# Kernel optimization log

Measured on AMD Instinct MI355X. Metric: run time of the kernel, lower is better.

## Reference

```python
"""Hybrid decoder block with parallel head groups: an S5 diagonal state-space group and a gated DeltaNet group.

Inputs:
  x : (BATCH, SEQ, D_MODEL) float32 residual stream
  p : (DEPTH, BATCH, SEQ, PLE_DIM) float32 per-layer input embeddings
  plus all learned parameters (stacked over DEPTH).
Output:
  (BATCH, SEQ, D_MODEL) float32, after the final RMSNorm.

Per layer: h += W_out [S5(u_s) * silu(z_s) ; GDN(q,k,v) * silu(z_d)] with all branch inputs taken
from one combined input projection of RMSNorm(h); then h += sigmoid(h W_g) * RMSNorm(p[i] W_p).
"""
import math
import jax, jax.numpy as jnp
from jax import lax

D_MODEL = 1024
BATCH = 16
SEQ = 2048
DEPTH = 1

D_MIX = D_MODEL
D_SSM = D_MIX // 2
D_DN = D_MIX - D_SSM
SSM_GROUP = 16
SSM_GROUPS = D_SSM // SSM_GROUP
SSM_STATE = 64
DN_HEAD_DIM = 128
DN_HEADS = D_DN // DN_HEAD_DIM
DN_CONV = 4
DN_CHUNK = 64
PLE_DIM = 256
NORM_EPS = 1e-6

SPLIT_1 = D_SSM
SPLIT_2 = SPLIT_1 + D_SSM
SPLIT_3 = SPLIT_2 + D_DN
SPLIT_4 = SPLIT_3 + D_DN
SPLIT_5 = SPLIT_4 + D_DN
SPLIT_6 = SPLIT_5 + D_DN
SPLIT_7 = SPLIT_6 + DN_HEADS
D_IN_PROJ = SPLIT_7 + DN_HEADS


def rms_norm(x, g):
    xf = x.astype(jnp.float32)
    y = xf * lax.rsqrt(jnp.mean(xf * xf, axis=-1, keepdims=True) + NORM_EPS)
    return (y * g.astype(jnp.float32)).astype(x.dtype)


def l2_normalize(x):
    return x * lax.rsqrt(jnp.sum(x * x, axis=-1, keepdims=True) + NORM_EPS)


def _complex_linear_combine(earlier, later):
    a1r, a1i, b1r, b1i = earlier
    a2r, a2i, b2r, b2i = later
    ar = a2r * a1r - a2i * a1i
    ai = a2r * a1i + a2i * a1r
    br = a2r * b1r - a2i * b1i + b2r
    bi = a2r * b1i + a2i * b1r + b2i
    return (ar, ai, br, bi)


def s5_branch(u, A_re, A_im, B_re, B_im, C_re, C_im, D, log_dt, w_glu, b_glu):
    """S5 MIMO diagonal SSM per group of 16 channels, ZOH discretisation, then GELU + GLU.
    u: (B, L, D_SSM) -> (B, L, D_SSM) float32"""
    f32 = jnp.float32
    bsz, L, _ = u.shape
    uf = u.astype(f32)
    ug = uf.reshape(bsz, L, SSM_GROUPS, SSM_GROUP)
    dt = jnp.exp(log_dt.astype(f32))[:, None]
    lr = A_re.astype(f32)
    li = A_im.astype(f32)
    mag = jnp.exp(lr * dt)
    ang = li * dt
    ab_r = mag * jnp.cos(ang)
    ab_i = mag * jnp.sin(ang)
    den = lr * lr + li * li
    nr = ab_r - 1.0
    ni = ab_i
    cr = (nr * lr + ni * li) / den
    ci = (ni * lr - nr * li) / den
    Br = B_re.astype(f32)
    Bi = B_im.astype(f32)
    bb_r = cr[..., None] * Br - ci[..., None] * Bi
    bb_i = cr[..., None] * Bi + ci[..., None] * Br
    bu_r = jnp.einsum('gph,blgh->blgp', bb_r, ug)
    bu_i = jnp.einsum('gph,blgh->blgp', bb_i, ug)
    a_r = jnp.broadcast_to(ab_r, (1, L) + ab_r.shape)
    a_i = jnp.broadcast_to(ab_i, (1, L) + ab_i.shape)
    _, _, s_r, s_i = lax.associative_scan(_complex_linear_combine, (a_r, a_i, bu_r, bu_i), axis=1)
    y = (jnp.einsum('ghp,blgp->blgh', C_re.astype(f32), s_r)
         - jnp.einsum('ghp,blgp->blgh', C_im.astype(f32), s_i))
    y = y.reshape(bsz, L, D_SSM) + D.astype(f32) * uf
    y = jax.nn.gelu(y)
    y = y * jax.nn.sigmoid(y @ w_glu.astype(f32) + b_glu.astype(f32))
    return y


def causal_depthwise_conv(x, w):
    K, C = w.shape
    return lax.conv_general_dilated(x, w[:, None, :], window_strides=(1,), padding=((K - 1, 0),),
                                    dimension_numbers=('NWC', 'WIO', 'NWC'), feature_group_count=C)


def chunk_gated_delta_rule(q, k, v, g, beta):
    """q,k: (B,L,H,Dk) (q pre-scaled), v: (B,L,H,Dv), g: log decay (B,L,H), beta: (B,L,H).
    Recurrence S_t = exp(g_t) S_{t-1} (I - beta_t k_t k_t^T) + beta_t k_t v_t^T, o_t = S_t^T q_t."""
    f32 = jnp.float32
    bsz, L, H, Dk = q.shape
    Dv = v.shape[-1]
    C = DN_CHUNK
    N = L // C

    def to_chunks(t):
        return t.reshape(bsz, N, C, H, -1).transpose(0, 1, 3, 2, 4)

    q, k, v = to_chunks(q), to_chunks(k), to_chunks(v)
    g = g.reshape(bsz, N, C, H).transpose(0, 1, 3, 2)
    beta = beta.reshape(bsz, N, C, H).transpose(0, 1, 3, 2)
    g = jnp.cumsum(g, axis=-1)
    causal = jnp.tril(jnp.ones((C, C), dtype=bool))
    strict = jnp.tril(jnp.ones((C, C), dtype=bool), k=-1)
    diff = g[..., :, None] - g[..., None, :]
    decay = jnp.where(causal, jnp.exp(jnp.where(causal, diff, 0.0)), 0.0)
    k_beta = k * beta[..., None]
    v_beta = v * beta[..., None]
    lower = jnp.where(strict, jnp.einsum('bnhid,bnhjd->bnhij', k_beta, k) * decay, 0.0)
    tri = lower + jnp.eye(C, dtype=f32)
    rhs = jnp.concatenate([v_beta, k_beta * jnp.exp(g)[..., None]], axis=-1)
    sol = lax.linalg.triangular_solve(tri, rhs, left_side=True, lower=True, unit_diagonal=True)
    u = sol[..., :Dv]
    w = sol[..., Dv:]
    attn_intra = jnp.where(causal, jnp.einsum('bnhid,bnhjd->bnhij', q, k) * decay, 0.0)

    def step(S, inp):
        q_c, k_c, u_c, w_c, g_c, a_c = inp
        v_new = u_c - jnp.einsum('bhck,bhkv->bhcv', w_c, S)
        o = (jnp.einsum('bhck,bhkv->bhcv', q_c * jnp.exp(g_c)[..., None], S)
             + jnp.einsum('bhij,bhjv->bhiv', a_c, v_new))
        g_last = g_c[..., -1]
        k_dec = k_c * jnp.exp(g_last[..., None] - g_c)[..., None]
        S = S * jnp.exp(g_last)[..., None, None] + jnp.einsum('bhck,bhcv->bhkv', k_dec, v_new)
        return S, o

    xs = tuple(jnp.moveaxis(t, 1, 0) for t in (q, k, u, w, g, attn_intra))
    S0 = jnp.zeros((bsz, H, Dk, Dv), dtype=f32)
    _, o = lax.scan(step, S0, xs)
    o = jnp.moveaxis(o, 0, 1).transpose(0, 1, 3, 2, 4).reshape(bsz, L, H, Dv)
    return o


def gated_deltanet_branch(q, k, v, z, b_raw, a_raw, conv_w, A_log, dt_bias, norm_g):
    """Gated DeltaNet head group. q,k,v,z: (B,L,D_DN); b_raw,a_raw: (B,L,DN_HEADS) -> (B,L,D_DN)"""
    f32 = jnp.float32
    bsz, L, _ = q.shape
    qkv = jnp.concatenate([q, k, v], axis=-1).astype(f32)
    qkv = jax.nn.silu(causal_depthwise_conv(qkv, conv_w.astype(f32)))
    q, k, v = jnp.split(qkv, [D_DN, 2 * D_DN], axis=-1)
    q = l2_normalize(q.reshape(bsz, L, DN_HEADS, DN_HEAD_DIM)) * (DN_HEAD_DIM ** -0.5)
    k = l2_normalize(k.reshape(bsz, L, DN_HEADS, DN_HEAD_DIM))
    v = v.reshape(bsz, L, DN_HEADS, DN_HEAD_DIM)
    beta = jax.nn.sigmoid(b_raw.astype(f32))
    g = -jnp.exp(A_log.astype(f32)) * jax.nn.softplus(a_raw.astype(f32) + dt_bias.astype(f32))
    o = chunk_gated_delta_rule(q, k, v, g, beta)
    zf = z.astype(f32).reshape(bsz, L, DN_HEADS, DN_HEAD_DIM)
    o = rms_norm(o, norm_g) * jax.nn.silu(zf)
    return o.reshape(bsz, L, D_DN)


def setup_inputs(seed: int = 0) -> dict:
    key = jax.random.key(seed)
    ks = jax.random.split(key, 24)
    f32 = jnp.float32
    nrm = lambda k, s, sc: jax.random.normal(k, s, f32) * sc
    x = jax.random.normal(ks[0], (BATCH, SEQ, D_MODEL), f32)
    p = jax.random.normal(ks[1], (DEPTH, BATCH, SEQ, PLE_DIM), f32)
    norm_mix_g = 1.0 + nrm(ks[2], (DEPTH, D_MODEL), 0.02)
    w_in = nrm(ks[3], (DEPTH, D_MODEL, D_IN_PROJ), D_MODEL ** -0.5)
    n_idx = jnp.arange(SSM_STATE, dtype=f32)
    ssm_A_re = -0.5 + nrm(ks[4], (DEPTH, SSM_GROUPS, SSM_STATE), 0.01)
    ssm_A_im = math.pi * n_idx + nrm(ks[5], (DEPTH, SSM_GROUPS, SSM_STATE), 0.01)
    ssm_B_re = nrm(ks[6], (DEPTH, SSM_GROUPS, SSM_STATE, SSM_GROUP), (2 * SSM_GROUP) ** -0.5)
    ssm_B_im = nrm(ks[7], (DEPTH, SSM_GROUPS, SSM_STATE, SSM_GROUP), (2 * SSM_GROUP) ** -0.5)
    ssm_C_re = nrm(ks[8], (DEPTH, SSM_GROUPS, SSM_GROUP, SSM_STATE), SSM_STATE ** -0.5)
    ssm_C_im = nrm(ks[9], (DEPTH, SSM_GROUPS, SSM_GROUP, SSM_STATE), SSM_STATE ** -0.5)
    ssm_D = nrm(ks[10], (DEPTH, D_SSM), 1.0)
    ssm_log_dt = jax.random.uniform(ks[11], (DEPTH, SSM_GROUPS), f32, math.log(1e-3), math.log(1e-1))
    ssm_w_glu = nrm(ks[12], (DEPTH, D_SSM, D_SSM), D_SSM ** -0.5)
    ssm_b_glu = nrm(ks[13], (DEPTH, D_SSM), 0.01)
    dn_conv_w = nrm(ks[14], (DEPTH, DN_CONV, 3 * D_DN), DN_CONV ** -0.5)
    dn_A_log = jnp.log(jax.random.uniform(ks[15], (DEPTH, DN_HEADS), f32, 1.0, 16.0))
    dt0 = jnp.exp(jax.random.uniform(ks[16], (DEPTH, DN_HEADS), f32, math.log(1e-3), math.log(1e-1)))
    dn_dt_bias = dt0 + jnp.log(-jnp.expm1(-dt0))
    dn_norm_g = 1.0 + nrm(ks[17], (DEPTH, DN_HEAD_DIM), 0.02)
    w_out = nrm(ks[18], (DEPTH, D_MIX, D_MODEL), D_MIX ** -0.5)
    w_ple_proj = nrm(ks[19], (DEPTH, PLE_DIM, D_MODEL), PLE_DIM ** -0.5)
    ple_norm_g = 1.0 + nrm(ks[20], (DEPTH, D_MODEL), 0.02)
    w_ple_gate = nrm(ks[21], (DEPTH, D_MODEL, D_MODEL), D_MODEL ** -0.5)
    final_norm_g = 1.0 + nrm(ks[22], (D_MODEL,), 0.02)
    return {"x": x, "p": p, "norm_mix_g": norm_mix_g, "w_in": w_in,
            "ssm_A_re": ssm_A_re, "ssm_A_im": ssm_A_im, "ssm_B_re": ssm_B_re, "ssm_B_im": ssm_B_im,
            "ssm_C_re": ssm_C_re, "ssm_C_im": ssm_C_im, "ssm_D": ssm_D, "ssm_log_dt": ssm_log_dt,
            "ssm_w_glu": ssm_w_glu, "ssm_b_glu": ssm_b_glu,
            "dn_conv_w": dn_conv_w, "dn_A_log": dn_A_log, "dn_dt_bias": dn_dt_bias, "dn_norm_g": dn_norm_g,
            "w_out": w_out, "w_ple_proj": w_ple_proj, "ple_norm_g": ple_norm_g, "w_ple_gate": w_ple_gate,
            "final_norm_g": final_norm_g}


def reference(x, p, norm_mix_g, w_in, ssm_A_re, ssm_A_im, ssm_B_re, ssm_B_im, ssm_C_re, ssm_C_im,
              ssm_D, ssm_log_dt, ssm_w_glu, ssm_b_glu, dn_conv_w, dn_A_log, dn_dt_bias, dn_norm_g,
              w_out, w_ple_proj, ple_norm_g, w_ple_gate, final_norm_g):
    h = x
    for i in range(DEPTH):
        a = rms_norm(h, norm_mix_g[i])
        proj = a @ w_in[i]
        u_s, z_s, q, k, v, z_d, b_raw, a_raw = jnp.split(
            proj, [SPLIT_1, SPLIT_2, SPLIT_3, SPLIT_4, SPLIT_5, SPLIT_6, SPLIT_7], axis=-1)
        y_s = s5_branch(u_s, ssm_A_re[i], ssm_A_im[i], ssm_B_re[i], ssm_B_im[i], ssm_C_re[i],
                        ssm_C_im[i], ssm_D[i], ssm_log_dt[i], ssm_w_glu[i], ssm_b_glu[i])
        y_s = y_s * jax.nn.silu(z_s.astype(jnp.float32))
        y_d = gated_deltanet_branch(q, k, v, z_d, b_raw, a_raw, dn_conv_w[i], dn_A_log[i],
                                    dn_dt_bias[i], dn_norm_g[i])
        mix = jnp.concatenate([y_s, y_d], axis=-1).astype(h.dtype) @ w_out[i]
        h = h + mix
        e = rms_norm(p[i] @ w_ple_proj[i], ple_norm_g[i])
        h = h + jax.nn.sigmoid(h @ w_ple_gate[i]) * e
    return rms_norm(h, final_norm_g)
```

## Files before the change

kernel.hip:

```cpp
#include <hip/hip_runtime.h>
#include <hip/hip_cooperative_groups.h>
#include <cstdio>
namespace cg = cooperative_groups;

#ifndef REP0
#define REP0 1
#endif
#ifndef REP1
#define REP1 1
#endif
#ifndef REP2
#define REP2 1
#endif
#ifndef REP3
#define REP3 1
#endif
#ifndef REP4
#define REP4 1
#endif
#ifndef MULTI_LAUNCH
#define MULTI_LAUNCH 0
#endif

typedef _Float16 h16;
typedef __attribute__((ext_vector_type(8))) _Float16 h16x8;
typedef __attribute__((ext_vector_type(4))) _Float16 h16x4;
typedef __attribute__((ext_vector_type(4))) float f32x4;
typedef __attribute__((ext_vector_type(2))) float v2f;

#define MFMA(a, b, c) __builtin_amdgcn_mfma_f32_16x16x32_f16((a), (b), (c), 0, 0, 0)

constexpr int T_TOK = 32768;
constexpr int SEQ = 2048;
constexpr int NPH = 8;
constexpr int LDP = 3072;
constexpr int SMEM_BYTES = 72704;

constexpr size_t SZ_WIN = (size_t)3200 * 1024 * 2;
constexpr size_t SZ_WGLU = (size_t)512 * 512 * 2;
constexpr size_t SZ_WOUT = (size_t)1024 * 1024 * 2;
constexpr size_t SZ_WPP = (size_t)1024 * 256 * 2;
constexpr size_t SZ_WGATE = (size_t)1024 * 1024 * 2;
constexpr size_t OFF_WIN = 0;
constexpr size_t OFF_WGLU = OFF_WIN + SZ_WIN;
constexpr size_t OFF_WOUT = OFF_WGLU + SZ_WGLU;
constexpr size_t OFF_WPP = OFF_WOUT + SZ_WOUT;
constexpr size_t OFF_WGATE = OFF_WPP + SZ_WPP;
constexpr size_t OFF_PB = OFF_WGATE + SZ_WGATE;
constexpr size_t OFF_PROJ = OFF_PB + (size_t)T_TOK * 256 * 2;
constexpr size_t OFF_AB = OFF_PROJ + (size_t)T_TOK * LDP * 2;
constexpr size_t OFF_KTAB = OFF_AB + (size_t)T_TOK * 8 * 4;
constexpr size_t OFF_ETAB = OFF_KTAB + (size_t)32 * 33 * 256 * 2;
constexpr size_t OFF_FTAB = OFF_ETAB + (size_t)32 * 128 * 512 * 2;
constexpr size_t OFF_ALPOW = OFF_FTAB + (size_t)32 * 512 * 128 * 2;
constexpr size_t OFF_DL = OFF_ALPOW + (size_t)32 * 64 * 2 * 4;
constexpr size_t OFF_EPART = OFF_DL + (size_t)2048 * 4;
constexpr size_t OFF_OPART = OFF_EPART + (size_t)T_TOK * 16 * 4;
constexpr size_t OFF_MIXIN = OFF_OPART + (size_t)T_TOK * 16 * 4;
constexpr size_t OFF_WP = OFF_MIXIN + (size_t)T_TOK * 1024 * 2;
constexpr size_t OFF_QGP = OFF_WP + (size_t)2048 * 64 * 128 * 2;
constexpr size_t OFF_KDT = OFF_QGP + (size_t)2048 * 64 * 128 * 2;
constexpr size_t OFF_UT = OFF_KDT + (size_t)2048 * 128 * 64 * 2;
constexpr size_t OFF_ATP = OFF_UT + (size_t)2048 * 128 * 64 * 2;
constexpr size_t OFF_EH = OFF_ATP + (size_t)2048 * 64 * 64 * 2;
constexpr size_t OFF_BAR = OFF_EH + (size_t)T_TOK * 1024 * 2;
constexpr size_t WS_END = OFF_BAR + 16384;
constexpr size_t OFF_CTR = OFF_BAR + 15360;
constexpr size_t OUT_OFF_A0 = 0;
constexpr size_t OUT_OFF_SF = 0;
constexpr size_t OUT_OFF_YPRE = (size_t)T_TOK * 1024 * 2;
constexpr size_t OUT_OFF_ZT = OUT_OFF_YPRE + (size_t)T_TOK * 512 * 2;

struct Params {
  const float* in[23];
  float* out;
  unsigned char* ws;
  int ph_lo, ph_hi;
};

enum { I_X = 0, I_P, I_NMG, I_WIN, I_ARE, I_AIM, I_BRE, I_BIM, I_CRE, I_CIM, I_D, I_LOGDT, I_WGLU, I_BGLU,
       I_CONVW, I_ALOG, I_DTB, I_DNG, I_WOUT, I_WPP, I_PLEG, I_WGATE, I_FING };

__device__ __forceinline__ float wave_sum(float v) {
#pragma unroll
  for (int o = 32; o > 0; o >>= 1) v += __shfl_xor(v, o);
  return v;
}
__device__ __forceinline__ float sum16(float v) {
  v += __shfl_xor(v, 1); v += __shfl_xor(v, 2); v += __shfl_xor(v, 4); v += __shfl_xor(v, 8);
  return v;
}
__device__ __forceinline__ float sigmoidf_(float x) { return __builtin_amdgcn_rcpf(1.f + __expf(-x)); }
__device__ __forceinline__ float siluf_(float x) { return x * __builtin_amdgcn_rcpf(1.f + __expf(-x)); }
__device__ __forceinline__ float gelu_tanh(float y) {
  float z = 0.7978845608028654f * (y + 0.044715f * y * y * y);
  return y * __builtin_amdgcn_rcpf(1.f + __expf(-2.f * z));
}
__device__ __forceinline__ h16x8 pack8(f32x4 lo, f32x4 hi) {
  h16x8 r;
  r[0] = (h16)lo[0]; r[1] = (h16)lo[1]; r[2] = (h16)lo[2]; r[3] = (h16)lo[3];
  r[4] = (h16)hi[0]; r[5] = (h16)hi[1]; r[6] = (h16)hi[2]; r[7] = (h16)hi[3];
  return r;
}
__device__ __forceinline__ int perm_pos(int n) { return (n & ~31) + (((n & 15) >> 2) << 3) + (((n >> 4) & 1) << 2) + (n & 3); }
__device__ __forceinline__ int perm_inv(int pos) {
  int q5 = pos & 31, qq = q5 >> 3, jj = q5 & 7;
  return (pos & ~31) + (jj < 4 ? 4 * qq + jj : 16 + 4 * qq + (jj - 4));
}

__device__ void transpose_w(const float* __restrict__ W, int K, int N, int Npad, h16* __restrict__ WT, int t, float* tile) {
  const int ntn = Npad / 64;
  const int kt = t / ntn, nt = t % ntn, k0 = kt * 64, n0 = nt * 64;
  const int tx = threadIdx.x & 63, ty = threadIdx.x >> 6;
  for (int r = 0; r < 16; ++r) {
    int k = ty * 16 + r, n = n0 + tx;
    tile[k * 65 + tx] = (n < N) ? W[(size_t)(k0 + k) * N + n] : 0.f;
  }
  __syncthreads();
  for (int r = 0; r < 16; ++r) {
    int n = ty * 16 + r;
    WT[(size_t)(n0 + n) * K + k0 + tx] = (h16)tile[tx * 65 + n];
  }
  __syncthreads();
}

__device__ void ssm_table_item(const Params& p, int g, int d, float* lds) {
  float2* sAp = (float2*)lds;
  float2* sW = sAp + 64;
  const int tid = threadIdx.x;
  h16* KTAB = (h16*)(p.ws + OFF_KTAB);
  h16* ETAB = (h16*)(p.ws + OFF_ETAB);
  h16* FTAB = (h16*)(p.ws + OFF_FTAB);
  float* ALPOW = (float*)(p.ws + OFF_ALPOW);
  float* sBr = lds + 256; float* sBi = sBr + 1024; float* sCr = sBi + 1024; float* sCi = sCr + 16 * 65;
  {
    const float4 vbr = ((const float4*)(p.in[I_BRE] + g * 1024))[tid], vbi = ((const float4*)(p.in[I_BIM] + g * 1024))[tid];
    const float4 vcr = ((const float4*)(p.in[I_CRE] + g * 1024))[tid], vci = ((const float4*)(p.in[I_CIM] + g * 1024))[tid];
    *(float4*)(sBr + tid * 4) = vbr; *(float4*)(sBi + tid * 4) = vbi;
    const int ch = (tid * 4) >> 6, cp = (tid * 4) & 63;
    sCr[ch * 65 + cp] = vcr.x; sCr[ch * 65 + cp + 1] = vcr.y; sCr[ch * 65 + cp + 2] = vcr.z; sCr[ch * 65 + cp + 3] = vcr.w;
    sCi[ch * 65 + cp] = vci.x; sCi[ch * 65 + cp + 1] = vci.y; sCi[ch * 65 + cp + 2] = vci.z; sCi[ch * 65 + cp + 3] = vci.w;
  }
  if (tid < 64) {
    const int pp = tid;
    float lr = p.in[I_ARE][g * 64 + pp], li = p.in[I_AIM][g * 64 + pp], dt = expf(p.in[I_LOGDT][g]);
    float mag = expf(lr * dt), ang = li * dt;
    float abr = mag * cosf(ang), abi = mag * sinf(ang);
// ... 19 lines not shown
        acc += cr * wbr - ci * wbi;
      }
      if (d == 0 && h == hp) acc += p.in[I_D][g * 16 + h];
      KTAB[(size_t)(g * 33 + d + 1) * 256 + h * 16 + hp] = (h16)acc;
      if (d == 0) KTAB[(size_t)(g * 33) * 256 + tid] = (h16)0.f;
    }
    {
      const int i = 31 - d;
#pragma unroll
      for (int r = 0; r < 4; ++r) {
        int idx = tid + 256 * r, pp = idx >> 4, hp = idx & 15;
        float2 W = sW[pp];
        float br = sBr[pp * 16 + hp], bi = sBi[pp * 16 + hp];
        float wbr = W.x * br - W.y * bi, wbi = W.x * bi + W.y * br;
        ETAB[((size_t)g * 128 + pp) * 512 + i * 16 + hp] = (h16)wbr;
        ETAB[((size_t)g * 128 + 64 + pp) * 512 + i * 16 + hp] = (h16)wbi;
      }
    }
  }
  if (d >= 1) {
    const int j = d - 1;
#pragma unroll
    for (int r = 0; r < 4; ++r) {
      int idx = tid + 256 * r, h = idx >> 6, pp = idx & 63;
      float2 Ap = sAp[pp];
      float cr = sCr[h * 65 + pp], ci = sCi[h * 65 + pp];
      float re = cr * Ap.x - ci * Ap.y, im = cr * Ap.y + ci * Ap.x;
      FTAB[((size_t)g * 512 + j * 16 + h) * 128 + pp] = (h16)re;
      FTAB[((size_t)g * 512 + j * 16 + h) * 128 + 64 + pp] = (h16)(-im);
    }
  }
  __syncthreads();
}

__device__ void phase0(const Params& p, unsigned char* smem) {
  const int bid = blockIdx.x, nb = gridDim.x, tid = threadIdx.x, wid = tid >> 6, lane = tid & 63;
  float* tile = (float*)smem;
  for (int t = bid; t < 1440; t += nb) {
    if (t < 800) transpose_w(p.in[I_WIN], 1024, 3080, 3200, (h16*)(p.ws + OFF_WIN), t, tile);
    else if (t < 864) transpose_w(p.in[I_WGLU], 512, 512, 512, (h16*)(p.ws + OFF_WGLU), t - 800, tile);
    else if (t < 1120) transpose_w(p.in[I_WOUT], 1024, 1024, 1024, (h16*)(p.ws + OFF_WOUT), t - 864, tile);
    else if (t < 1184) transpose_w(p.in[I_WPP], 256, 1024, 1024, (h16*)(p.ws + OFF_WPP), t - 1120, tile);
    else transpose_w(p.in[I_WGATE], 1024, 1024, 1024, (h16*)(p.ws + OFF_WGATE), t - 1184, tile);
  }
  for (int it = bid; it < 32 * 33; it += nb) ssm_table_item(p, it / 33, it % 33, (float*)smem);
  {
    h16* A0 = (h16*)((unsigned char*)p.out + OUT_OFF_A0);
    const float* x = p.in[I_X];
    const float4* g4 = (const float4*)p.in[I_NMG];
    for (int row = bid * 4 + wid; row < T_TOK; row += nb * 4) {
      const float4* xr = (const float4*)(x + (size_t)row * 1024);
      float4 v[4];
      float ss = 0.f;
#pragma unroll
      for (int i = 0; i < 4; ++i) {
        v[i] = xr[lane + i * 64];
        ss += v[i].x * v[i].x + v[i].y * v[i].y + v[i].z * v[i].z + v[i].w * v[i].w;
      }
      ss = wave_sum(ss);
      float rstd = rsqrtf(ss * (1.f / 1024.f) + 1e-6f);
#pragma unroll
      for (int i = 0; i < 4; ++i) {
        float4 g = g4[lane + i * 64];
        h16x4 o;
        o[0] = (h16)(v[i].x * rstd * g.x); o[1] = (h16)(v[i].y * rstd * g.y);
        o[2] = (h16)(v[i].z * rstd * g.z); o[3] = (h16)(v[i].w * rstd * g.w);
        *(h16x4*)(A0 + (size_t)row * 1024 + (lane + i * 64) * 4) = o;
      }
    }
  }
  {
    h16* PB = (h16*)(p.ws + OFF_PB);
    const float4* p4 = (const float4*)p.in[I_P];
    const size_t n4 = (size_t)T_TOK * 256 / 4;
    for (size_t i = (size_t)bid * 256 + tid; i < n4; i += (size_t)nb * 256) {
      float4 v = p4[i];
      h16x4 o;
      o[0] = (h16)v.x; o[1] = (h16)v.y; o[2] = (h16)v.z; o[3] = (h16)v.w;
      *(h16x4*)(PB + i * 4) = o;
    }
  }
}

enum { EPI_PROJ = 0, EPI_GLU, EPI_PLE, EPI_OUT, EPI_GATE };

template <int EPI>
__device__ __forceinline__ void gemm_tile(const Params& p, const h16* __restrict__ A, int lda, const h16* __restrict__ Bt, int ldb,
                                          int K, int brow, int bcol, unsigned char* smem) {
  const int tid = threadIdx.x, wid = tid >> 6, lane = tid & 63, wr = wid >> 1, wc = wid & 1, fr = lane & 15, fq = lane >> 4;
  f32x4 acc[4][4];
#pragma unroll
  for (int m = 0; m < 4; ++m)
#pragma unroll
    for (int n = 0; n < 4; ++n) acc[m][n] = f32x4{0.f, 0.f, 0.f, 0.f};
  const int nk = K / 64;
  const h16* ga[4]; const h16* gb[4];
#pragma unroll
  for (int i = 0; i < 4; ++i) {
    const int L = tid + 256 * i, row = L >> 3, cs = (L & 7) ^ (row & 7);
    ga[i] = A + (size_t)(brow + row) * lda + cs * 8;
    gb[i] = Bt + (size_t)(bcol + row) * ldb + cs * 8;
  }
#define GEMM_STAGE(t_, buf_) do { \
    unsigned char* sa_ = smem + (buf_) * 32768 + tid * 16; \
    _Pragma("unroll") for (int i_ = 0; i_ < 4; ++i_) { \
      __builtin_amdgcn_global_load_lds((const unsigned*)(ga[i_] + (t_) * 64), (unsigned*)(sa_ + i_ * 4096), 16, 0, 0); \
      __builtin_amdgcn_global_load_lds((const unsigned*)(gb[i_] + (t_) * 64), (unsigned*)(sa_ + 16384 + i_ * 4096), 16, 0, 0); \
    } \
  } while (0)
  GEMM_STAGE(0, 0);
  for (int t = 0; t < nk; ++t) {
    asm volatile("s_waitcnt vmcnt(0)" ::: "memory");
    __syncthreads();
    if (t + 1 < nk) GEMM_STAGE(t + 1, (t + 1) & 1);
    const unsigned char* SA = smem + (t & 1) * 32768;
    const unsigned char* SB = SA + 16384;
#pragma unroll
    for (int kk = 0; kk < 2; ++kk) {
      h16x8 af[4], bf[4];
      const int pos = ((kk * 4 + fq) ^ (fr & 7)) << 4;
#pragma unroll
      for (int m = 0; m < 4; ++m) {
        af[m] = *(const h16x8*)(SA + (wr * 64 + m * 16 + fr) * 128 + pos);
        bf[m] = *(const h16x8*)(SB + (wc * 64 + m * 16 + fr) * 128 + pos);
      }
#pragma unroll
      for (int m = 0; m < 4; ++m)
#pragma unroll
        for (int n = 0; n < 4; ++n) acc[m][n] = MFMA(af[m], bf[n], acc[m][n]);
    }
  }
#undef GEMM_STAGE
  __syncthreads();
  float* CT = (float*)smem;
  const int c4 = tid & 31, col = bcol + c4 * 4, r0 = tid >> 5;
  float4 pre_f[16];
  h16x4 pre_a[16], pre_b[16];
  float4 cst = {0.f, 0.f, 0.f, 0.f};
  if constexpr (EPI == EPI_OUT) {
#pragma unroll
    for (int it = 0; it < 16; ++it) pre_f[it] = *(const float4*)(p.in[I_X] + ((size_t)brow + it * 8 + r0) * 1024 + col);
  } else if constexpr (EPI == EPI_GLU) {
    cst = *(const float4*)(p.in[I_BGLU] + col);
#pragma unroll
    for (int it = 0; it < 16; ++it) {
      const size_t row = (size_t)brow + it * 8 + r0;
      pre_a[it] = *(const h16x4*)((const h16*)((unsigned char*)p.out + OUT_OFF_YPRE) + row * 512 + col);
      pre_b[it] = *(const h16x4*)((const h16*)(p.ws + OFF_PROJ) + row * LDP + 512 + col);
    }
  } else if constexpr (EPI == EPI_GATE) {
    cst = *(const float4*)(p.in[I_PLEG] + col);
#pragma unroll
    for (int it = 0; it < 16; ++it) {
      const size_t row = (size_t)brow + it * 8 + r0;
      pre_a[it] = *(const h16x4*)((const h16*)(p.ws + OFF_EH) + row * 1024 + col);
      pre_b[it] = *(const h16x4*)((const h16*)(p.ws + OFF_PROJ) + row * 1024 + col);
    }
    if (tid < 128) {
      const float4 e0 = *(const float4*)((const float*)(p.ws + OFF_EPART) + ((size_t)brow + tid) * 8);
      const float4 e1 = *(const float4*)((const float*)(p.ws + OFF_EPART) + ((size_t)brow + tid) * 8 + 4);
      ((float*)(smem + 67584))[tid] = rsqrtf((e0.x + e0.y + e0.z + e0.w + e1.x + e1.y + e1.z + e1.w) * (1.f / 1024.f) + 1e-6f);
    }
  }
#pragma unroll
  for (int m = 0; m < 4; ++m)
#pragma unroll
    for (int n = 0; n < 4; ++n)
#pragma unroll
      for (int j = 0; j < 4; ++j) CT[(wr * 64 + m * 16 + fq * 4 + j) * 132 + wc * 64 + n * 16 + fr] = acc[m][n][j];
  __syncthreads();
#pragma unroll
  for (int it = 0; it < 16; ++it) {
    const int rl = it * 8 + r0;
    const size_t row = (size_t)brow + rl;
    const float4 v = *(const float4*)(CT + rl * 132 + c4 * 4);
    if constexpr (EPI == EPI_PROJ) {
      if (bcol < 3072) {
        h16x4 o; o[0] = (h16)v.x; o[1] = (h16)v.y; o[2] = (h16)v.z; o[3] = (h16)v.w;
        *(h16x4*)((h16*)(p.ws + OFF_PROJ) + row * LDP + col) = o;
      } else if (c4 < 2) {
        *(float4*)((float*)(p.ws + OFF_AB) + row * 8 + c4 * 4) = v;
      }
    } else if constexpr (EPI == EPI_GLU) {
      const h16x4 y = pre_a[it], z = pre_b[it];
      h16x4 o;
      o[0] = (h16)((float)y[0] * sigmoidf_(v.x + cst.x) * siluf_((float)z[0]));
      o[1] = (h16)((float)y[1] * sigmoidf_(v.y + cst.y) * siluf_((float)z[1]));
      o[2] = (h16)((float)y[2] * sigmoidf_(v.z + cst.z) * siluf_((float)z[2]));
      o[3] = (h16)((float)y[3] * sigmoidf_(v.w + cst.w) * siluf_((float)z[3]));
      *(h16x4*)((h16*)(p.ws + OFF_MIXIN) + row * 1024 + col) = o;
    } else if constexpr (EPI == EPI_PLE) {
      h16x4 o; o[0] = (h16)v.x; o[1] = (h16)v.y; o[2] = (h16)v.z; o[3] = (h16)v.w;
      *(h16x4*)((h16*)(p.ws + OFF_EH) + row * 1024 + col) = o;
      float s = v.x * v.x + v.y * v.y + v.z * v.z + v.w * v.w;
      s = sum16(s); s += __shfl_xor(s, 16);
      if (c4 == 0) ((float*)(p.ws + OFF_EPART))[row * 8 + (bcol >> 7)] = s;
    } else if constexpr (EPI == EPI_OUT) {
      const float4 xv = pre_f[it];
      h16x4 o; o[0] = (h16)(xv.x + v.x); o[1] = (h16)(xv.y + v.y); o[2] = (h16)(xv.z + v.z); o[3] = (h16)(xv.w + v.w);
      *(h16x4*)((h16*)(p.ws + OFF_PROJ) + row * 1024 + col) = o;
    } else if constexpr (EPI == EPI_GATE) {
      const float rs = ((const float*)(smem + 67584))[rl];
      const h16x4 eh = pre_a[it], hb = pre_b[it];
      float4 hv;
      hv.x = (float)hb[0] + sigmoidf_(v.x) * ((float)eh[0] * rs * cst.x);
      hv.y = (float)hb[1] + sigmoidf_(v.y) * ((float)eh[1] * rs * cst.y);
      hv.z = (float)hb[2] + sigmoidf_(v.z) * ((float)eh[2] * rs * cst.z);
      hv.w = (float)hb[3] + sigmoidf_(v.w) * ((float)eh[3] * rs * cst.w);
      {
        h16x4 o; o[0] = (h16)hv.x; o[1] = (h16)hv.y; o[2] = (h16)hv.z; o[3] = (h16)hv.w;
        *(h16x4*)((h16*)(p.ws + OFF_MIXIN) + row * 1024 + col) = o;
      }
      float s = hv.x * hv.x + hv.y * hv.y + hv.z * hv.z + hv.w * hv.w;
      s = sum16(s); s += __shfl_xor(s, 16);
      if (c4 == 0) ((float*)(p.ws + OFF_OPART))[row * 8 + (bcol >> 7)] = s;
    }
  }
  __syncthreads();
}

__device__ void ssm_item(const Params& p, int b, int g, unsigned char* smem) {
  float* LOCAL = (float*)smem;
  h16* SPREV = (h16*)(smem + 33792);
  h16* KT = (h16*)(smem + 51200);
  unsigned char* ERING = smem + 33792;
  unsigned char* FRING = smem;
  int tid_ = threadIdx.x;
  asm volatile("" : "+v"(tid_));
  const int tid = tid_, w = tid >> 6, lane = tid & 63, fr = lane & 15, fq = lane >> 4;
  const h16* PROJ = (const h16*)(p.ws + OFF_PROJ);
  const h16* Eg = (const h16*)(p.ws + OFF_ETAB) + (size_t)g * 128 * 512;
  const h16* Kg = (const h16*)(p.ws + OFF_KTAB) + (size_t)g * 33 * 256;
  const h16* Fg = (const h16*)(p.ws + OFF_FTAB) + (size_t)g * 512 * 128;
  const float* ALPOW = (const float*)(p.ws + OFF_ALPOW);
  h16* YPRE = (h16*)((unsigned char*)p.out + OUT_OFF_YPRE);
  const int nchunk = w * 16 + fr;
  const size_t tok0 = (size_t)b * SEQ + (size_t)nchunk * 32;
  h16x8 uf[16];
#pragma unroll
  for (int ks = 0; ks < 16; ++ks) {
    const int i = 2 * ks + (fq >> 1);
    uf[ks] = *(const h16x8*)(PROJ + (tok0 + i) * LDP + g * 16 + (fq & 1) * 8);
  }
#pragma unroll
  for (int ks = 0; ks < 16; ++ks) asm volatile("" : "+v"(uf[ks]));
  const h16* esrc[2];
#pragma unroll
  for (int i = 0; i < 2; ++i) { const int L = tid + 256 * i, row = L >> 5, cp = L & 31; esrc[i] = Eg + (size_t)row * 512 + ((cp ^ row) << 3); }
#define E_STAGE(it_) do { \
    _Pragma("unroll") for (int i_ = 0; i_ < 2; ++i_) \
      __builtin_amdgcn_global_load_lds((const unsigned*)(esrc[i_] + (size_t)((it_) >> 1) * 16 * 512 + ((it_) & 1) * 256), \
                                       (unsigned*)(ERING + ((it_) & 3) * 8192 + (tid + 256 * i_) * 16), 16, 0, 0); } while (0)
  E_STAGE(0); E_STAGE(1); E_STAGE(2);
#pragma unroll 1
  for (int mt = 0; mt < 8; ++mt) {
    f32x4 acc = {0.f, 0.f, 0.f, 0.f};
#pragma unroll
    for (int hf = 0; hf < 2; ++hf) {
      const int it = mt * 2 + hf;
      if (it <= 13) asm volatile("s_waitcnt vmcnt(4)" ::: "memory");
      else if (it == 14) asm volatile("s_waitcnt vmcnt(2)" ::: "memory");
      else asm volatile("s_waitcnt vmcnt(0)" ::: "memory");
      asm volatile("s_waitcnt lgkmcnt(0)" ::: "memory");
      __builtin_amdgcn_s_barrier();
      asm volatile("" ::: "memory");
      if (it + 3 < 16) E_STAGE(it + 3);
      const unsigned char* slot = ERING + (it & 3) * 8192 + fr * 512;
#pragma unroll
      for (int ks = 0; ks < 8; ++ks) {
        h16x8 a = *(const h16x8*)(slot + (((ks * 4 + fq) ^ fr) << 4));
        acc = MFMA(a, uf[hf * 8 + ks], acc);
      }
    }
    *(f32x4*)(LOCAL + nchunk * 132 + mt * 16 + fq * 4) = acc;
  }
#undef E_STAGE
  __syncthreads();
  for (int idx = tid; idx < 33 * 256 / 8; idx += 256) *(h16x8*)(KT + idx * 8) = *(const h16x8*)(Kg + idx * 8);
  if (tid < 64) {
    const int pp = tid;
    const float ar = ALPOW[(g * 64 + pp) * 2], ai = ALPOW[(g * 64 + pp) * 2 + 1];
    float sr = 0.f, si = 0.f;
#pragma unroll 4
    for (int c = 0; c < 64; ++c) {
      SPREV[c * 136 + pp] = (h16)sr;
      SPREV[c * 136 + 64 + pp] = (h16)si;
      float lr = LOCAL[c * 132 + pp], li = LOCAL[c * 132 + 64 + pp];
      float nr = ar * sr - ai * si + lr;
      float ni = ar * si + ai * sr + li;
      sr = nr; si = ni;
    }
  }
  asm volatile("s_waitcnt vmcnt(0)" ::: "memory");
  __syncthreads();
  h16x8 sf[4];
#pragma unroll
  for (int ks = 0; ks < 4; ++ks) sf[ks] = *(const h16x8*)(SPREV + nchunk * 136 + ks * 32 + fq * 8);
  const h16* fsrc = Fg + (size_t)(tid >> 4) * 128 + (((tid & 15) ^ (tid >> 4)) << 3);
#define F_STAGE(j_) __builtin_amdgcn_global_load_lds((const unsigned*)(fsrc + (size_t)((j_) < 31 ? (j_) : 31) * 16 * 128), \
                                                     (unsigned*)(FRING + ((j_) & 7) * 4096 + tid * 16), 16, 0, 0)
  F_STAGE(0); F_STAGE(1); F_STAGE(2);
#pragma unroll 1
  for (int j = 0; j < 32; ++j) {
    if (j == 0) asm volatile("s_waitcnt vmcnt(2)" ::: "memory");
    else if (j == 1) asm volatile("s_waitcnt vmcnt(3)" ::: "memory");
    else if (j == 2) asm volatile("s_waitcnt vmcnt(4)" ::: "memory");
    else asm volatile("s_waitcnt vmcnt(5)" ::: "memory");
    asm volatile("s_waitcnt lgkmcnt(0)" ::: "memory");
    __builtin_amdgcn_s_barrier();
    asm volatile("" ::: "memory");
    F_STAGE(j + 3);
    asm volatile("" ::: "memory");
    f32x4 acc = {0.f, 0.f, 0.f, 0.f}, acc2 = {0.f, 0.f, 0.f, 0.f};
#pragma unroll
    for (int ks = 0; ks < 16; ++ks) {
      if (2 * ks <= j) {
        const int dd = j - 2 * ks - (fq >> 1) + 1;
        h16x8 a = *(const h16x8*)(KT + dd * 256 + fr * 16 + (fq & 1) * 8);
        if (ks & 1) acc2 = MFMA(a, uf[ks], acc2); else acc = MFMA(a, uf[ks], acc);
      }
    }
    const unsigned char* slot = FRING + (j & 7) * 4096 + fr * 256;
#pragma unroll
    for (int ks = 0; ks < 4; ++ks) {
      h16x8 a = *(const h16x8*)(slot + (((ks * 4 + fq) ^ fr) << 4));
      if (ks & 1) acc2 = MFMA(a, sf[ks], acc2); else acc = MFMA(a, sf[ks], acc);
    }
    h16x4 o;
    o[0] = (h16)gelu_tanh(acc[0] + acc2[0]);
    o[1] = (h16)gelu_tanh(acc[1] + acc2[1]);
    o[2] = (h16)gelu_tanh(acc[2] + acc2[2]);
    o[3] = (h16)gelu_tanh(acc[3] + acc2[3]);
    *(h16x4*)(YPRE + (tok0 + j) * 512 + g * 16 + fq * 4) = o;
    asm volatile("" ::: "memory");
  }
#undef F_STAGE
  asm volatile("s_waitcnt vmcnt(0)" ::: "memory");
  __syncthreads();
}

__device__ void gdn_pre_item(const Params& p, int item, unsigned char* smem) {
  h16* QH = (h16*)smem;
  h16* KH = (h16*)(smem + 17408);
  h16* VH = (h16*)(smem + 34816);
  float* Ld = (float*)(smem + 52224);
  h16* Limg = (h16*)(smem + 56576);
  h16* Dimg = (h16*)(smem + 60672);
  float* sG = (float*)(smem + 69632);
  float* sBeta = (float*)(smem + 69888);
  float* sEG = (float*)(smem + 70144);
  float* sBG = (float*)(smem + 70400);
  float* sEL = (float*)(smem + 70656);
  int tid_ = threadIdx.x;
  asm volatile("" : "+v"(tid_));
  const int tid = tid_, w = tid >> 6, lane = tid & 63, fr = lane & 15, fq = lane >> 4;
  const int c = item & 31, h = (item >> 5) & 3, b = item >> 7;
  const h16* PROJ = (const h16*)(p.ws + OFF_PROJ);
  const float* AB = (const float*)(p.ws + OFF_AB);
  const float* convw = p.in[I_CONVW];
  h16* WPi = (h16*)(p.ws + OFF_WP) + (size_t)item * 64 * 128;
  h16* QGPi = (h16*)(p.ws + OFF_QGP) + (size_t)item * 64 * 128;
  h16* KDTi = (h16*)(p.ws + OFF_KDT) + (size_t)item * 128 * 64;
  h16* UTi = (h16*)(p.ws + OFF_UT) + (size_t)item * 128 * 64;
  h16* ATPi = (h16*)(p.ws + OFF_ATP) + (size_t)item * 64 * 64;
  h16* ZTi = (h16*)((unsigned char*)p.out + OUT_OFF_ZT) + (size_t)item * 128 * 64;
  float* DL = (float*)(p.ws + OFF_DL);
  {
    const h16x8 z8 = {(h16)0.f, (h16)0.f, (h16)0.f, (h16)0.f, (h16)0.f, (h16)0.f, (h16)0.f, (h16)0.f};
    *(h16x8*)(Limg + tid * 8) = z8; *(h16x8*)(Limg + 2048 + tid * 8) = z8;
  }
  {
    const int ch0 = (tid & 15) * 8, t0 = (tid >> 4) * 4;
#pragma unroll 1
// ... 424 lines not shown
    XcdBarrier b; b.bar = bar; b.x = xb_xcc_id(); b.st = st;
    if (threadIdx.x == 0) (void)xb_add(&bar[XB_XCNT(b.x)], 1u);
    return b;
}
__device__ __forceinline__ void xcd_barrier_complete(unsigned* bar, unsigned x, unsigned& nloc, unsigned& nx) {
    const unsigned G = gridDim.x * gridDim.y * gridDim.z;
    unsigned sum, cnt, mine, sp = 0u;
    for (;;) {
        sum = 0u; cnt = 0u; mine = 0u;
#pragma unroll
        for (unsigned j = 0; j < 16; ++j) { const unsigned c = xb_ld(&bar[XB_XCNT(j)]); sum += c; cnt += (c > 0u) ? 1u : 0u; mine = (j == x) ? c : mine; }
        if (sum == G) break;
        __builtin_amdgcn_s_sleep(1);
        if ((++sp & 255u) == 0u) { if (xb_ld(&bar[XB_TMO])) break; if (sp > XB_SPIN_CAP) { atomicAdd(&bar[XB_TMO], 1u); break; } }
    }
    nloc = mine > 0u ? mine : 1u; nx = cnt > 0u ? cnt : 1u;
}

__device__ __forceinline__ void xcd_barrier(const XcdBarrier& b) {
    asm volatile("s_waitcnt vmcnt(0)" ::: "memory");
    __syncthreads();
    if (threadIdx.x == 0) {
        unsigned* bar = b.bar;
        __builtin_amdgcn_s_waitcnt(0);
        unsigned nloc = b.st[0], nx = b.st[1];
        if (nloc == 0u) { xcd_barrier_complete(bar, b.x, nloc, nx); b.st[0] = nloc; b.st[1] = nx; }
        const unsigned old = xb_add(&bar[XB_XSUB(b.x)], 1u);
        const unsigned gen = old / nloc;
        if (old + 1u == (gen + 1u) * nloc) {
            __builtin_amdgcn_fence(__ATOMIC_RELEASE, "agent");
            asm volatile("s_waitcnt vmcnt(0)" ::: "memory");
            const unsigned og = xb_add(&bar[XB_TOP], 1u);
            const unsigned tg = og / nx;
            if (og + 1u == (tg + 1u) * nx) xb_add(&bar[XB_TOPGEN], 1u);
            else XB_SPIN(xb_ld(&bar[XB_TOPGEN]) == tg, bar);
            __builtin_amdgcn_fence(__ATOMIC_ACQUIRE, "agent");
            xb_add(&bar[XB_XGEN(b.x)], 1u);
            asm volatile("s_waitcnt vmcnt(0)" ::: "memory");
        } else {
            XB_SPIN(xb_ld(&bar[XB_XGEN(b.x)]) == gen, bar);
            __builtin_amdgcn_fence(__ATOMIC_ACQUIRE, "agent");
            asm volatile("s_waitcnt vmcnt(0)" ::: "memory");
        }
    }
    __syncthreads();
}

#ifndef ONLY_PH
#define ONLY_PH -1
#endif
#define RUNPH(n) ((ONLY_PH < 0 || ONLY_PH == (n)) && p.ph_lo <= (n) && (n) <= p.ph_hi)
#define SYNCPH(n) do { if (p.ph_lo <= (n) && (n) < p.ph_hi) xcd_barrier(xb); } while (0)
__global__ void __launch_bounds__(256, 2) hymba_mega(Params p) {
  __shared__ __attribute__((aligned(16))) unsigned char smem[SMEM_BYTES];
  cg::grid_group grid = cg::this_grid();
  const int bid = blockIdx.x, nb = gridDim.x;
  if (p.ph_lo < 0) grid.sync();
  XcdBarrier xb;
  {
    volatile LAS unsigned* st = (volatile LAS unsigned*)(smem + SMEM_BYTES - 16);
    if (threadIdx.x == 0) { st[0] = 0u; st[1] = 0u; st[2] = 0u; st[3] = 0u; }
    __syncthreads();
    if (p.ph_lo < p.ph_hi) xb = xcd_barrier_post((unsigned*)(p.ws + OFF_BAR), st);
    else { xb.bar = (unsigned*)(p.ws + OFF_BAR); xb.x = 0; xb.st = st; }
  }
  {
    if (RUNPH(0)) for (int rep = 0; rep < REP0; ++rep) {
      if (rep) grid.sync();
      phase0(p, smem);
    }
    SYNCPH(0);
    if (RUNPH(1)) for (int rep = 0; rep < REP1; ++rep) {
      if (rep) grid.sync();
      const h16* A0 = (const h16*)((unsigned char*)p.out + OUT_OFF_A0);
      const h16* W = (const h16*)(p.ws + OFF_WIN);
      const int xl = bid & 7, nxb = nb >> 3;
      if (nb & 7) { for (int t = bid; t < 256 * 25; t += nb) gemm_tile<EPI_PROJ>(p, A0, 1024, W, 1024, 1024, (t / 25) * 128, (t % 25) * 128, smem); }
      else for (int u = bid >> 3; u < 800; u += nxb) {
        const int mb = u / 200, v = u % 200;
        gemm_tile<EPI_PROJ>(p, A0, 1024, W, 1024, 1024, (xl * 32 + mb * 8 + (v & 7)) * 128, (v >> 3) * 128, smem);
      }
    }
    SYNCPH(1);
    if (RUNPH(2)) for (int rep = 0; rep < REP2; ++rep) {
      if (rep) grid.sync();
      for (int it = bid; it < 512 + 2048; it += nb) {
        if (it < 2048) gdn_pre_item(p, it, smem);
        else ssm_item(p, (it - 2048) >> 5, (it - 2048) & 31, smem);
      }
    }
    SYNCPH(2);
    if (RUNPH(3)) {
      if (bid < 64) gdn_chain(p, bid, smem);
      const int xl = bid & 7;
      unsigned* ctr = (unsigned*)(p.ws + OFF_CTR) + xl * 16;
      volatile int* bc = (volatile int*)(smem + SMEM_BYTES - 4);
      const h16* YPRE = (const h16*)((unsigned char*)p.out + OUT_OFF_YPRE);
      for (;;) {
        __syncthreads();
        if (threadIdx.x == 0) *bc = (int)atomicAdd(ctr, 1u);
        __syncthreads();
        const int u = *bc;
        if (u >= 128 + 256) break;
        if (u < 128) gemm_tile<EPI_GLU>(p, YPRE, 512, (const h16*)(p.ws + OFF_WGLU), 512, 512, (xl * 32 + (u >> 2)) * 128, (u & 3) * 128, smem);
        else gemm_tile<EPI_PLE>(p, (const h16*)(p.ws + OFF_PB), 256, (const h16*)(p.ws + OFF_WPP), 256, 256, (xl * 32 + ((u - 128) >> 3)) * 128, ((u - 128) & 7) * 128, smem);
      }
    }
    SYNCPH(3);
    if (RUNPH(4)) {
      for (int it = bid; it < 2048; it += nb) gdn_out_item(p, it, smem);
    }
    SYNCPH(4);
    if (RUNPH(5)) {
      const int xl = bid & 7, nxb = nb >> 3;
      if (nb & 7) { for (int t = bid; t < 2048; t += nb) gemm_tile<EPI_OUT>(p, (const h16*)(p.ws + OFF_MIXIN), 1024, (const h16*)(p.ws + OFF_WOUT), 1024, 1024, (t >> 3) * 128, (t & 7) * 128, smem); }
      else for (int u = bid >> 3; u < 256; u += nxb)
        gemm_tile<EPI_OUT>(p, (const h16*)(p.ws + OFF_MIXIN), 1024, (const h16*)(p.ws + OFF_WOUT), 1024, 1024, (xl * 32 + (u >> 6) * 8 + (u & 7)) * 128, ((u >> 3) & 7) * 128, smem);
    }
    SYNCPH(5);
    if (RUNPH(6)) {
      const int xl = bid & 7, nxb = nb >> 3;
      if (nb & 7) { for (int t = bid; t < 2048; t += nb) gemm_tile<EPI_GATE>(p, (const h16*)(p.ws + OFF_PROJ), 1024, (const h16*)(p.ws + OFF_WGATE), 1024, 1024, (t >> 3) * 128, (t & 7) * 128, smem); }
      else for (int u = bid >> 3; u < 256; u += nxb)
        gemm_tile<EPI_GATE>(p, (const h16*)(p.ws + OFF_PROJ), 1024, (const h16*)(p.ws + OFF_WGATE), 1024, 1024, (xl * 32 + (u >> 6) * 8 + (u & 7)) * 128, ((u >> 3) & 7) * 128, smem);
    }
    SYNCPH(6);
    if (RUNPH(7)) {
      const int wid = threadIdx.x >> 6, lane = threadIdx.x & 63;
      const float* OPART = (const float*)(p.ws + OFF_OPART);
      const float4* g4 = (const float4*)p.in[I_FING];
      const h16* H2B = (const h16*)(p.ws + OFF_MIXIN);
      for (int row = bid * 4 + wid; row < T_TOK; row += nb * 4) {
        float s = (lane < 8) ? OPART[(size_t)row * 8 + lane] : 0.f;
        const h16x8 a = *(const h16x8*)(H2B + (size_t)row * 1024 + lane * 8);
        const h16x8 b = *(const h16x8*)(H2B + (size_t)row * 1024 + 512 + lane * 8);
        s = wave_sum(s);
        const float rstd = rsqrtf(s * (1.f / 1024.f) + 1e-6f);
        float4* orow = (float4*)(p.out + (size_t)row * 1024);
        const float4 g0 = g4[lane * 2], g1 = g4[lane * 2 + 1], g2 = g4[128 + lane * 2], g3 = g4[128 + lane * 2 + 1];
        float4 o0, o1, o2, o3;
        o0.x = (float)a[0] * rstd * g0.x; o0.y = (float)a[1] * rstd * g0.y; o0.z = (float)a[2] * rstd * g0.z; o0.w = (float)a[3] * rstd * g0.w;
        o1.x = (float)a[4] * rstd * g1.x; o1.y = (float)a[5] * rstd * g1.y; o1.z = (float)a[6] * rstd * g1.z; o1.w = (float)a[7] * rstd * g1.w;
        o2.x = (float)b[0] * rstd * g2.x; o2.y = (float)b[1] * rstd * g2.y; o2.z = (float)b[2] * rstd * g2.z; o2.w = (float)b[3] * rstd * g2.w;
        o3.x = (float)b[4] * rstd * g3.x; o3.y = (float)b[5] * rstd * g3.y; o3.z = (float)b[6] * rstd * g3.z; o3.w = (float)b[7] * rstd * g3.w;
        orow[lane * 2] = o0; orow[lane * 2 + 1] = o1; orow[128 + lane * 2] = o2; orow[128 + lane * 2 + 1] = o3;
      }
    }
  }
}

extern "C" void kernel_launch(void* const* d_in, const int* in_sizes, int n_in, void* d_out, int out_size, void* d_ws, size_t ws_size,
                              hipStream_t stream) {
  static int grid_blocks = 0;
  if (!grid_blocks) {
    int dev = 0, cus = 0, per_cu = 0;
    hipGetDevice(&dev);
    hipDeviceGetAttribute(&cus, hipDeviceAttributeMultiprocessorCount, dev);
    hipOccupancyMaxActiveBlocksPerMultiprocessor(&per_cu, hymba_mega, 256, 0);
    if (per_cu > 2) per_cu = 2;
    if (per_cu < 1) per_cu = 1;
    grid_blocks = cus * per_cu;
  }
  if (n_in != 23 || ws_size < WS_END || out_size != T_TOK * 1024) {
    fprintf(stderr, "kernel_launch: unexpected sizes n_in=%d ws=%zu (need %zu) out=%d\n", n_in, ws_size, (size_t)WS_END, out_size);
    return;
  }
  Params p{};
  for (int i = 0; i < 23; ++i) p.in[i] = (const float*)d_in[i];
  p.out = (float*)d_out;
  p.ws = (unsigned char*)d_ws;
  if (hipMemsetAsync((unsigned char*)d_ws + OFF_BAR, 0, 16384, stream) != hipSuccess) { fprintf(stderr, "kernel_launch: memset of control words failed\n"); return; }
#if MULTI_LAUNCH
  for (int ph = 0; ph < NPH; ++ph) {
    p.ph_lo = ph; p.ph_hi = ph;
    hipLaunchKernelGGL(hymba_mega, dim3(grid_blocks), dim3(256), 0, stream, p);
  }
#else
  p.ph_lo = 0; p.ph_hi = NPH - 1;
  void* args[] = {&p};
  hipError_t e = hipLaunchCooperativeKernel((void*)hymba_mega, dim3(grid_blocks), dim3(256), args, 0, stream);
  if (e != hipSuccess) fprintf(stderr, "cooperative launch failed: %s (grid %d)\n", hipGetErrorString(e), grid_blocks);
#endif
}
```

Before: 974.4 us.

## Hoist S5 chunk-local state computation into a separate batched GEMM phase

The per-group S5 input u_s is now written in a group-major layout from the input projection epilogue. The chunk-local state contributions (E table times inputs) are computed by the generic tiled MFMA GEMM in a new phase, run alongside the GDN preprocessing. The SSM item then just loads these precomputed local states instead of streaming the E table through an LDS ring. This adds a phase and grid barrier, plus extra fp32 global traffic for the local-state buffer, in exchange for better GEMM efficiency and less serial work per SSM item. The scan loop also batches its LDS loads in groups of eight.

Result: no change. 964.4 us (-1.0%).

```diff
diff --git a/kernel.hip b/kernel.hip
--- a/kernel.hip
+++ b/kernel.hip
@@ -32,7 +32,7 @@
 
 constexpr int T_TOK = 32768;
 constexpr int SEQ = 2048;
-constexpr int NPH = 8;
+constexpr int NPH = 9;
 constexpr int LDP = 3072;
 constexpr int SMEM_BYTES = 72704;
 
@@ -63,6 +63,8 @@
 constexpr size_t OFF_UT = OFF_KDT + (size_t)2048 * 128 * 64 * 2;
 constexpr size_t OFF_ATP = OFF_UT + (size_t)2048 * 128 * 64 * 2;
 constexpr size_t OFF_EH = OFF_ATP + (size_t)2048 * 64 * 64 * 2;
+constexpr size_t OFF_US = OFF_EH;
+constexpr size_t OFF_LOCALG = OFF_EH + (size_t)32 * T_TOK * 16 * 2;
 constexpr size_t OFF_BAR = OFF_EH + (size_t)T_TOK * 1024 * 2;
 constexpr size_t WS_END = OFF_BAR + 16384;
 constexpr size_t OFF_CTR = OFF_BAR + 15360;
@@ -248,7 +250,7 @@
   }
 }
 
-enum { EPI_PROJ = 0, EPI_GLU, EPI_PLE, EPI_OUT, EPI_GATE };
+enum { EPI_PROJ = 0, EPI_GLU, EPI_PLE, EPI_OUT, EPI_GATE, EPI_LOCAL };
 
 template <int EPI>
 __device__ __forceinline__ void gemm_tile(const Params& p, const h16* __restrict__ A, int lda, const h16* __restrict__ Bt, int ldb,
@@ -341,12 +343,17 @@
     const size_t row = (size_t)brow + rl;
     const float4 v = *(const float4*)(CT + rl * 132 + c4 * 4);
     if constexpr (EPI == EPI_PROJ) {
-      if (bcol < 3072) {
+      if (bcol < 512) {
+        h16x4 o; o[0] = (h16)v.x; o[1] = (h16)v.y; o[2] = (h16)v.z; o[3] = (h16)v.w;
+        *(h16x4*)((h16*)(p.ws + OFF_US) + ((size_t)(col >> 4) * T_TOK + row) * 16 + (col & 15)) = o;
+      } else if (bcol < 3072) {
         h16x4 o; o[0] = (h16)v.x; o[1] = (h16)v.y; o[2] = (h16)v.z; o[3] = (h16)v.w;
         *(h16x4*)((h16*)(p.ws + OFF_PROJ) + row * LDP + col) = o;
       } else if (c4 < 2) {
         *(float4*)((float*)(p.ws + OFF_AB) + row * 8 + c4 * 4) = v;
       }
+    } else if constexpr (EPI == EPI_LOCAL) {
+      *(float4*)((float*)(p.ws + OFF_LOCALG) + row * 128 + col) = v;
     } else if constexpr (EPI == EPI_GLU) {
       const h16x4 y = pre_a[it], z = pre_b[it];
       h16x4 o;
@@ -406,55 +413,43 @@
 #pragma unroll
   for (int ks = 0; ks < 16; ++ks) {
     const int i = 2 * ks + (fq >> 1);
-    uf[ks] = *(const h16x8*)(PROJ + (tok0 + i) * LDP + g * 16 + (fq & 1) * 8);
+    uf[ks] = *(const h16x8*)((const h16*)(p.ws + OFF_US) + ((size_t)g * T_TOK + tok0 + i) * 16 + (fq & 1) * 8);
   }
 #pragma unroll
   for (int ks = 0; ks < 16; ++ks) asm volatile("" : "+v"(uf[ks]));
-  const h16* esrc[2];
-#pragma unroll
-  for (int i = 0; i < 2; ++i) { const int L = tid + 256 * i, row = L >> 5, cp = L & 31; esrc[i] = Eg + (size_t)row * 512 + ((cp ^ row) << 3); }
-#define E_STAGE(it_) do { \
-    _Pragma("unroll") for (int i_ = 0; i_ < 2; ++i_) \
-      __builtin_amdgcn_global_load_lds((const unsigned*)(esrc[i_] + (size_t)((it_) >> 1) * 16 * 512 + ((it_) & 1) * 256), \
-                                       (unsigned*)(ERING + ((it_) & 3) * 8192 + (tid + 256 * i_) * 16), 16, 0, 0); } while (0)
-  E_STAGE(0); E_STAGE(1); E_STAGE(2);
-#pragma unroll 1
-  for (int mt = 0; mt < 8; ++mt) {
-    f32x4 acc = {0.f, 0.f, 0.f, 0.f};
-#pragma unroll
-    for (int hf = 0; hf < 2; ++hf) {
-      const int it = mt * 2 + hf;
-      if (it <= 13) asm volatile("s_waitcnt vmcnt(4)" ::: "memory");
-      else if (it == 14) asm volatile("s_waitcnt vmcnt(2)" ::: "memory");
-      else asm volatile("s_waitcnt vmcnt(0)" ::: "memory");
-      asm volatile("s_waitcnt lgkmcnt(0)" ::: "memory");
-      __builtin_amdgcn_s_barrier();
-      asm volatile("" ::: "memory");
-      if (it + 3 < 16) E_STAGE(it + 3);
-      const unsigned char* slot = ERING + (it & 3) * 8192 + fr * 512;
-#pragma unroll
-      for (int ks = 0; ks < 8; ++ks) {
-        h16x8 a = *(const h16x8*)(slot + (((ks * 4 + fq) ^ fr) << 4));
-        acc = MFMA(a, uf[hf * 8 + ks], acc);
-      }
-    }
-    *(f32x4*)(LOCAL + nchunk * 132 + mt * 16 + fq * 4) = acc;
-  }
-#undef E_STAGE
-  __syncthreads();
-  for (int idx = tid; idx < 33 * 256 / 8; idx += 256) *(h16x8*)(KT + idx * 8) = *(const h16x8*)(Kg + idx * 8);
+  {
+    const float* lg = (const float*)(p.ws + OFF_LOCALG) + ((size_t)g * 1024 + (size_t)b * 64) * 128;
+#pragma unroll
+    for (int i = 0; i < 8; ++i) {
+      const int idx = tid + 256 * i, c = idx >> 5, s4 = idx & 31;
+      *(float4*)(LOCAL + c * 132 + s4 * 4) = *(const float4*)(lg + (size_t)c * 128 + s4 * 4);
+    }
+  }
+  {
+    h16x8 kt[5];
+#pragma unroll
+    for (int i = 0; i < 5; ++i) { const int idx = tid + 256 * i; kt[i] = *(const h16x8*)(Kg + (idx < 1056 ? idx : 1055) * 8); }
+#pragma unroll
+    for (int i = 0; i < 5; ++i) { const int idx = tid + 256 * i; if (idx < 1056) *(h16x8*)(KT + idx * 8) = kt[i]; }
+  }
+  __syncthreads();
   if (tid < 64) {
     const int pp = tid;
     const float ar = ALPOW[(g * 64 + pp) * 2], ai = ALPOW[(g * 64 + pp) * 2 + 1];
     float sr = 0.f, si = 0.f;
-#pragma unroll 4
-    for (int c = 0; c < 64; ++c) {
-      SPREV[c * 136 + pp] = (h16)sr;
-      SPREV[c * 136 + 64 + pp] = (h16)si;
-      float lr = LOCAL[c * 132 + pp], li = LOCAL[c * 132 + 64 + pp];
-      float nr = ar * sr - ai * si + lr;
-      float ni = ar * si + ai * sr + li;
-      sr = nr; si = ni;
+#pragma unroll 1
+    for (int c8 = 0; c8 < 8; ++c8) {
+      float lr[8], li[8];
+#pragma unroll
+      for (int k = 0; k < 8; ++k) { lr[k] = LOCAL[(c8 * 8 + k) * 132 + pp]; li[k] = LOCAL[(c8 * 8 + k) * 132 + 64 + pp]; }
+#pragma unroll
+      for (int k = 0; k < 8; ++k) {
+        SPREV[(c8 * 8 + k) * 136 + pp] = (h16)sr;
+        SPREV[(c8 * 8 + k) * 136 + 64 + pp] = (h16)si;
+        const float nr = ar * sr - ai * si + lr[k];
+        const float ni = ar * si + ai * sr + li[k];
+        sr = nr; si = ni;
+      }
     }
   }
   asm volatile("s_waitcnt vmcnt(0)" ::: "memory");
@@ -1045,15 +1040,18 @@
       }
     }
     SYNCPH(1);
-    if (RUNPH(2)) for (int rep = 0; rep < REP2; ++rep) {
-      if (rep) grid.sync();
-      for (int it = bid; it < 512 + 2048; it += nb) {
-        if (it < 2048) gdn_pre_item(p, it, smem);
-        else ssm_item(p, (it - 2048) >> 5, (it - 2048) & 31, smem);
+    if (RUNPH(2)) {
+      for (int it = bid; it < 256 + 2048; it += nb) {
+        if (it < 256) gemm_tile<EPI_LOCAL>(p, (const h16*)(p.ws + OFF_US), 512, (const h16*)(p.ws + OFF_ETAB) + (size_t)(it >> 3) * 128 * 512, 512, 512, it * 128, 0, smem);
+        else gdn_pre_item(p, it - 256, smem);
       }
     }
     SYNCPH(2);
     if (RUNPH(3)) {
+      for (int it = bid; it < 512; it += nb) ssm_item(p, it >> 5, it & 31, smem);
+    }
+    SYNCPH(3);
+    if (RUNPH(4)) {
       if (bid < 64) gdn_chain(p, bid, smem);
       const int xl = bid & 7;
       unsigned* ctr = (unsigned*)(p.ws + OFF_CTR) + xl * 16;
@@ -1069,26 +1067,26 @@
         else gemm_tile<EPI_PLE>(p, (const h16*)(p.ws + OFF_PB), 256, (const h16*)(p.ws + OFF_WPP), 256, 256, (xl * 32 + ((u - 128) >> 3)) * 128, ((u - 128) & 7) * 128, smem);
       }
     }
-    SYNCPH(3);
-    if (RUNPH(4)) {
-      for (int it = bid; it < 2048; it += nb) gdn_out_item(p, it, smem);
-    }
     SYNCPH(4);
     if (RUNPH(5)) {
+      for (int it = bid; it < 2048; it += nb) gdn_out_item(p, it, smem);
+    }
+    SYNCPH(5);
+    if (RUNPH(6)) {
       const int xl = bid & 7, nxb = nb >> 3;
       if (nb & 7) { for (int t = bid; t < 2048; t += nb) gemm_tile<EPI_OUT>(p, (const h16*)(p.ws + OFF_MIXIN), 1024, (const h16*)(p.ws + OFF_WOUT), 1024, 1024, (t >> 3) * 128, (t & 7) * 128, smem); }
       else for (int u = bid >> 3; u < 256; u += nxb)
         gemm_tile<EPI_OUT>(p, (const h16*)(p.ws + OFF_MIXIN), 1024, (const h16*)(p.ws + OFF_WOUT), 1024, 1024, (xl * 32 + (u >> 6) * 8 + (u & 7)) * 128, ((u >> 3) & 7) * 128, smem);
     }
-    SYNCPH(5);
-    if (RUNPH(6)) {
+    SYNCPH(6);
+    if (RUNPH(7)) {
       const int xl = bid & 7, nxb = nb >> 3;
       if (nb & 7) { for (int t = bid; t < 2048; t += nb) gemm_tile<EPI_GATE>(p, (const h16*)(p.ws + OFF_PROJ), 1024, (const h16*)(p.ws + OFF_WGATE), 1024, 1024, (t >> 3) * 128, (t & 7) * 128, smem); }
       else for (int u = bid >> 3; u < 256; u += nxb)
         gemm_tile<EPI_GATE>(p, (const h16*)(p.ws + OFF_PROJ), 1024, (const h16*)(p.ws + OFF_WGATE), 1024, 1024, (xl * 32 + (u >> 6) * 8 + (u & 7)) * 128, ((u >> 3) & 7) * 128, smem);
     }
-    SYNCPH(6);
-    if (RUNPH(7)) {
+    SYNCPH(7);
+    if (RUNPH(8)) {
       const int wid = threadIdx.x >> 6, lane = threadIdx.x & 63;
       const float* OPART = (const float*)(p.ws + OFF_OPART);
       const float4* g4 = (const float4*)p.in[I_FING];
```
